# Kernel tuning notes

Hardware: AMD Instinct MI355X
Metric: run time of the kernel (lower is better)

The kernel has to match this reference:

```python
import math
import jax
import jax.numpy as jnp
from jax import lax

D_MODEL = 1024
BATCH = 2
SEQ = 8192
DEPTH = 4
DEC_BATCH = 128
DEC_SEQ = 1
PAST_LEN = 8192

M_HEADDIM = 64
M_HEADS = D_MODEL // M_HEADDIM
M_INNER = M_HEADS * M_HEADDIM
M_GROUPS = 4
M_STATE = 128
CONV_W = 4
CONV_DIM = M_INNER + 2 * M_GROUPS * M_STATE
CHUNK = 128
DT_MIN = 0.001
DT_MAX = 0.1
S5_WIDTH = D_MODEL
S5_GSIZE = 16
S5_GROUPS = S5_WIDTH // S5_GSIZE
S5_STATE = 64
HEAD_DIM = 64
A_HEADS = D_MODEL // HEAD_DIM
KV_HEADS = 4
Q_PER_KV = A_HEADS // KV_HEADS
ROT_DIM = HEAD_DIM // 4
ROPE_THETA = 500000.0
WINDOW = 128
D_FF = 4 * D_MODEL
N_BRANCH = 3
EPS = 1e-6
WIN_BUF = min(WINDOW, PAST_LEN)

OFF_Z = 0
OFF_XBC = OFF_Z + M_INNER
OFF_DT = OFF_XBC + CONV_DIM
OFF_U = OFF_DT + M_HEADS
OFF_Q = OFF_U + S5_WIDTH
OFF_K = OFF_Q + A_HEADS * HEAD_DIM
OFF_V = OFF_K + KV_HEADS * HEAD_DIM
OFF_G = OFF_V + KV_HEADS * HEAD_DIM
IN_COLS = OFF_G + N_BRANCH * D_MODEL


def _rmsnorm(x, w):
    xf = x.astype(jnp.float32)
    y = xf * lax.rsqrt(jnp.mean(xf * xf, axis=-1, keepdims=True) + EPS)
    return (y * w.astype(jnp.float32)).astype(x.dtype)


def _rope(x, pos):
    half = ROT_DIM // 2
    inv_freq = jnp.exp(-(2.0 * jnp.arange(half, dtype=jnp.float32) / ROT_DIM) * math.log(ROPE_THETA))
    ang = pos.astype(jnp.float32)[:, None] * inv_freq[None, :]
    cos = jnp.cos(ang)[None, :, None, :]
    sin = jnp.sin(ang)[None, :, None, :]
    xf = x.astype(jnp.float32)
    x1 = xf[..., :half]
    x2 = xf[..., half:ROT_DIM]
    out = jnp.concatenate([x1 * cos - x2 * sin, x2 * cos + x1 * sin, xf[..., ROT_DIM:]], axis=-1)
    return out.astype(x.dtype)


def _causal_conv(xbc, buf, conv_w, conv_b):
    full = jnp.concatenate([buf.astype(xbc.dtype), xbc], axis=1)
    out = lax.conv_general_dilated(full, conv_w[:, None, :].astype(xbc.dtype), window_strides=(1,),
                                   padding='VALID', dimension_numbers=('NWC', 'WIO', 'NWC'),
                                   feature_group_count=CONV_DIM)
    return jax.nn.silu(out + conv_b.astype(xbc.dtype)), full[:, -(CONV_W - 1):]


def _ssd(x, dt, a_log, bm, cm, d_skip, h0):
    bsz, L = x.shape[0], x.shape[1]
    q = CHUNK if L % CHUNK == 0 else L
    nc = L // q
    hpg = M_HEADS // M_GROUPS
    A = -jnp.exp(a_log).reshape(M_GROUPS, hpg)
    xc = x.reshape(bsz, nc, q, M_GROUPS, hpg, M_HEADDIM)
    dtc = dt.reshape(bsz, nc, q, M_GROUPS, hpg)
    bc = bm.reshape(bsz, nc, q, M_GROUPS, M_STATE)
    cc = cm.reshape(bsz, nc, q, M_GROUPS, M_STATE)
    acum = jnp.cumsum(dtc * A, axis=2)
    acum_h = jnp.moveaxis(acum, 2, -1)
    seg = acum_h[..., :, None] - acum_h[..., None, :]
    causal = jnp.tril(jnp.ones((q, q), dtype=bool))
    decay = jnp.exp(jnp.where(causal, seg, -jnp.inf))
    cb = jnp.einsum('bctgn,bcsgn->bcgts', cc, bc)
    xdt = xc * dtc[..., None]
    y_diag = jnp.einsum('bcghts,bcsghp->bctghp', cb[:, :, :, None] * decay, xdt)
    decay_end = jnp.exp(acum[:, :, -1:] - acum)
    states = jnp.einsum('bcsgn,bcsgh,bcsghp->bcghpn', bc, decay_end * dtc, xc)
    chunk_decay = jnp.exp(acum[:, :, -1])

    def step(h, inp):
        st, dec = inp
        return h * dec[..., None, None] + st, h

    h0g = h0.reshape(bsz, M_GROUPS, hpg, M_HEADDIM, M_STATE)
    h_last, h_prev = lax.scan(step, h0g, (jnp.moveaxis(states, 1, 0), jnp.moveaxis(chunk_decay, 1, 0)))
    h_prev = jnp.moveaxis(h_prev, 0, 1)
    y_off = jnp.einsum('bctgn,bcghpn,bctgh->bctghp', cc, h_prev, jnp.exp(acum))
    y = y_diag + y_off + xc * d_skip.reshape(M_GROUPS, hpg)[:, :, None]
    return y.reshape(bsz, L, M_HEADS, M_HEADDIM), h_last.reshape(bsz, M_HEADS, M_HEADDIM, M_STATE)


def _mamba2(z, xbc, dt_raw, conv_buf, h0, conv_w, conv_b, dt_bias, a_log, m_d, m_norm_w):
    f32 = jnp.float32
    bsz, L = z.shape[0], z.shape[1]
    xbc_c, conv_new = _causal_conv(xbc, conv_buf, conv_w, conv_b)
    xbc_c = xbc_c.astype(f32)
    gn = M_GROUPS * M_STATE
    xs = xbc_c[..., :M_INNER].reshape(bsz, L, M_HEADS, M_HEADDIM)
    bm = xbc_c[..., M_INNER:M_INNER + gn].reshape(bsz, L, M_GROUPS, M_STATE)
    cm = xbc_c[..., M_INNER + gn:].reshape(bsz, L, M_GROUPS, M_STATE)
    dt = jax.nn.softplus(dt_raw.astype(f32) + dt_bias.astype(f32))
    y, h_last = _ssd(xs, dt, a_log.astype(f32), bm, cm, m_d.astype(f32), h0.astype(f32))
    y = y.reshape(bsz, L, M_INNER) * jax.nn.silu(z.astype(f32))
    yg = y.reshape(bsz, L, M_GROUPS, M_INNER // M_GROUPS)
    yg = yg * lax.rsqrt(jnp.mean(yg * yg, axis=-1, keepdims=True) + EPS)
    y = yg.reshape(bsz, L, M_INNER) * m_norm_w.astype(f32)
    return y.astype(z.dtype), conv_new, h_last.astype(h0.dtype)


def _s5(u, h0_re, h0_im, lam_re, lam_im, log_step, b_re, b_im, c_re, c_im, d_skip):
    f32 = jnp.float32
    bsz, L = u.shape[0], u.shape[1]
    uf = u.astype(f32).reshape(bsz, L, S5_GROUPS, S5_GSIZE)
    step = jnp.exp(log_step.astype(f32))[:, None]
    lr = lam_re.astype(f32)
    li = lam_im.astype(f32)
    mag = jnp.exp(lr * step)
    ab_re = mag * jnp.cos(li * step)
    ab_im = mag * jnp.sin(li * step)
    den = lr * lr + li * li
    nr = ab_re - 1.0
    ni = ab_im
    f_re = (nr * lr + ni * li) / den
    f_im = (ni * lr - nr * li) / den
    br = b_re.astype(f32)
    bi = b_im.astype(f32)
    bb_re = f_re[..., None] * br - f_im[..., None] * bi
    bb_im = f_re[..., None] * bi + f_im[..., None] * br
    bu_re = jnp.einsum('blgi,gni->blgn', uf, bb_re)
    bu_im = jnp.einsum('blgi,gni->blgn', uf, bb_im)
    a_re = jnp.broadcast_to(ab_re[None, None], (1, L, S5_GROUPS, S5_STATE))
    a_im = jnp.broadcast_to(ab_im[None, None], (1, L, S5_GROUPS, S5_STATE))

    def combine(left, right):
        ar1, ai1, br1, bi1 = left
        ar2, ai2, br2, bi2 = right
        return (ar2 * ar1 - ai2 * ai1, ar2 * ai1 + ai2 * ar1,
                ar2 * br1 - ai2 * bi1 + br2, ar2 * bi1 + ai2 * br1 + bi2)

    p_re, p_im, s_re, s_im = lax.associative_scan(combine, (a_re, a_im, bu_re, bu_im), axis=1)
    hr0 = h0_re.astype(f32)[:, None]
    hi0 = h0_im.astype(f32)[:, None]
    h_re = p_re * hr0 - p_im * hi0 + s_re
    h_im = p_re * hi0 + p_im * hr0 + s_im
    y = (jnp.einsum('gon,blgn->blgo', c_re.astype(f32), h_re)
         - jnp.einsum('gon,blgn->blgo', c_im.astype(f32), h_im))
    y = y + d_skip.astype(f32).reshape(S5_GROUPS, S5_GSIZE) * uf
    y = jax.nn.gelu(y).reshape(bsz, L, S5_WIDTH)
    return y.astype(u.dtype), h_re[:, -1].astype(h0_re.dtype), h_im[:, -1].astype(h0_im.dtype)


def _sink_attend(q, k, v, q_pos, k_pos, sinks):
    s = jnp.einsum('bntkgd,bnskd->bnkgts', q.astype(jnp.float32), k.astype(jnp.float32)) * (HEAD_DIM ** -0.5)
    dpos = q_pos[:, :, None] - k_pos[:, None, :]
    valid = (dpos >= 0) & (dpos <= WINDOW) & (k_pos[:, None, :] >= 0)
    s = jnp.where(valid[None, :, None, None], s, -jnp.inf)
    sink = sinks.astype(jnp.float32).reshape(KV_HEADS, Q_PER_KV)[None, None, :, :, None, None]
    m = jnp.maximum(jnp.max(s, axis=-1, keepdims=True), sink)
    p = jnp.exp(s - m)
    denom = jnp.sum(p, axis=-1, keepdims=True) + jnp.exp(sink - m)
    return jnp.einsum('bnkgts,bnskd->bntkgd', p / denom, v.astype(jnp.float32))


def _attn_prompt(q, k, v, sinks):
    bsz, L = q.shape[0], q.shape[1]
    nb = L // WINDOW
    qb = q.reshape(bsz, nb, WINDOW, KV_HEADS, Q_PER_KV, HEAD_DIM)
    kb = k.reshape(bsz, nb, WINDOW, KV_HEADS, HEAD_DIM)
    vb = v.reshape(bsz, nb, WINDOW, KV_HEADS, HEAD_DIM)
    pad = jnp.zeros_like(kb[:, :1])
    k_ctx = jnp.concatenate([jnp.concatenate([pad, kb[:, :-1]], axis=1), kb], axis=2)
    v_ctx = jnp.concatenate([jnp.concatenate([pad, vb[:, :-1]], axis=1), vb], axis=2)
    q_pos = jnp.arange(L, dtype=jnp.int32).reshape(nb, WINDOW)
    k_pos = (jnp.arange(nb, dtype=jnp.int32)[:, None] - 1) * WINDOW + jnp.arange(2 * WINDOW, dtype=jnp.int32)[None, :]
    o = _sink_attend(qb, k_ctx, v_ctx, q_pos, k_pos, sinks)
    return o.reshape(bsz, L, A_HEADS * HEAD_DIM).astype(q.dtype)


def _attn_sample(q, k, v, k_buf, v_buf, sinks, pos0):
    bsz, T = q.shape[0], q.shape[1]
    k_all = jnp.concatenate([k_buf.astype(k.dtype), k], axis=1)
    v_all = jnp.concatenate([v_buf.astype(v.dtype), v], axis=1)
    qb = q.reshape(bsz, 1, T, KV_HEADS, Q_PER_KV, HEAD_DIM)
    q_pos = (pos0 + jnp.arange(T, dtype=jnp.int32))[None]
    k_pos = (pos0 - WIN_BUF + jnp.arange(WIN_BUF + T, dtype=jnp.int32))[None]
    o = _sink_attend(qb, k_all[:, None], v_all[:, None], q_pos, k_pos, sinks)
    return (o.reshape(bsz, T, A_HEADS * HEAD_DIM).astype(q.dtype),
            k_all[:, -WIN_BUF:], v_all[:, -WIN_BUF:])


def _layer(x, pos0, conv_buf, ssm_h0, s5_h0r, s5_h0i, k_buf, v_buf,
           norm1_w, w_in, conv_w, conv_b, dt_bias, a_log, m_d, m_norm_w, m_proj,
           s5_lam_re, s5_lam_im, s5_log_step, s5_b_re, s5_b_im, s5_c_re, s5_c_im, s5_d, s5_glu_w,
           attn_sinks, attn_o, w_out, norm2_w, mlp_up, mlp_down):
    bsz, L, _ = x.shape
    dty = x.dtype
    h = _rmsnorm(x, norm1_w)
    proj = h @ w_in.astype(dty)
    z = proj[..., OFF_Z:OFF_XBC]
    xbc = proj[..., OFF_XBC:OFF_DT]
    dt_raw = proj[..., OFF_DT:OFF_U]
    u = proj[..., OFF_U:OFF_Q]
    q_raw = proj[..., OFF_Q:OFF_K]
    k_raw = proj[..., OFF_K:OFF_V]
    v_raw = proj[..., OFF_V:OFF_G]
    g_pre = proj[..., OFF_G:]

    y_m, conv_new, ssm_new = _mamba2(z, xbc, dt_raw, conv_buf, ssm_h0, conv_w, conv_b,
# ... rest of the reference not shown
```

## Files before the change

### kernel.hip

```cpp
#include <hip/hip_runtime.h>
#include <hip/hip_cooperative_groups.h>
#include <cstdio>
#include <cstdint>
namespace cg = cooperative_groups;

#define DI __device__ __forceinline__
typedef unsigned short bf16_t;
typedef short bf16x8 __attribute__((ext_vector_type(8)));
typedef float f32x16 __attribute__((ext_vector_type(16)));
typedef float f32x4 __attribute__((ext_vector_type(4)));
#define MFMA32(a, b, c) __builtin_amdgcn_mfma_f32_32x32x16_bf16((a), (b), (c), 0, 0, 0)
#define MFMA16(a, b, c) __builtin_amdgcn_mfma_f32_16x16x32_bf16((a), (b), (c), 0, 0, 0)

#ifndef COOP_MODE
#define COOP_MODE 1
#endif
#ifndef PROBE_DUP
#define PROBE_DUP 0
#endif

constexpr int TP = 16384, TS = 128, T = TP + TS, SEQ = 8192;
constexpr int NIN = 8720, NINP = 8960;
constexpr int SMEM_BYTES = 73728;
constexpr float EPS = 1e-6f;
// ... 53 lines not shown
constexpr size_t WS_BBT = WS_HP + al256((size_t)2 * 64 * 16 * 64 * 128 * 2);
constexpr size_t WS_TOTAL = WS_BBT + al256((size_t)4 * 64 * 128 * 16 * 2);

struct P {
  const float *x_prompt, *x_sample, *state_ssm, *state_conv, *s5_sre, *s5_sim, *cache_k, *cache_v;
  const float *norm1_w, *w_in, *conv_w, *conv_b, *dt_bias, *a_log, *m_d, *m_norm_w, *m_proj;
  const float *lam_re, *lam_im, *log_step, *b_re, *b_im, *c_re, *c_im, *s5_d, *glu_w;
  const float *sinks, *attn_o, *w_out, *norm2_w, *mlp_up, *mlp_down, *final_w;
  float* out;
  char* ws;
#define WSACC(name, type, off) __device__ __forceinline__ type* name() const { return (type*)(ws + (off)); }
  WSACC(X, float, WS_X) WSACC(H, bf16_t, WS_H) WSACC(Z, bf16_t, WS_Z) WSACC(U, bf16_t, WS_U) WSACC(Q, bf16_t, WS_Q)
  WSACC(YM, bf16_t, WS_YM) WSACC(YS, bf16_t, WS_YS) WSACC(O, bf16_t, WS_O) WSACC(MG, bf16_t, WS_MG)
  WSACC(XBC, bf16_t, WS_XBC) WSACC(XBT, bf16_t, WS_XBT) WSACC(BC, bf16_t, WS_BC) WSACC(A2, bf16_t, WS_XBC)
  WSACC(K, bf16_t, WS_K) WSACC(VT, bf16_t, WS_VT) WSACC(G, bf16_t, WS_G) WSACC(DT, float, WS_DT) WSACC(ST, float, WS_ST)
  WSACC(CDEC, float, WS_CDEC) WSACC(HP, bf16_t, WS_HP) WSACC(BBT, bf16_t, WS_BBT) WSACC(S5S, float, WS_S5S) WSACC(S5P, float, WS_S5P) WSACC(ROPE, float2, WS_ROPE) WSACC(Wt, bf16_t, WS_WT)
#undef WSACC
};

typedef float f32x2_t __attribute__((ext_vector_type(2)));
typedef __bf16 bf16x2_t __attribute__((ext_vector_type(2)));
DI unsigned pack2(float a, float b) { const f32x2_t v = {a, b}; return __builtin_bit_cast(unsigned, __builtin_convertvector(v, bf16x2_t)); }
DI bf16_t f2bf(float x) { return (bf16_t)(pack2(x, 0.f) & 0xffffu); }
DI float bf2f(bf16_t b) { return __uint_as_float(((unsigned)b) << 16); }
DI float bflo(unsigned u) { return __uint_as_float(u << 16); }
DI float bfhi(unsigned u) { return __uint_as_float(u & 0xffff0000u); }
DI float frcp(float x) { return __builtin_amdgcn_rcpf(x); }
DI float silu_f(float x) { return x * frcp(1.f + __expf(-x)); }
DI float sigm_f(float x) { return frcp(1.f + __expf(-x)); }
DI float softplus_f(float x) { return x > 20.f ? x : log1pf(expf(x)); }
DI float gelu_tanh(float x) { float y = 0.7978845608028654f * (x + 0.044715f * x * x * x); float t = 1.f - 2.f * frcp(__expf(2.f * y) + 1.f); return 0.5f * x * (1.f + t); }
DI int crow(int i, int lh) { return (i & 3) + 8 * (i >> 2) + 4 * lh; }
DI int launder(int x) { asm volatile("" : "+v"(x)); return x; }
DI int tidx() { int t = __builtin_amdgcn_workitem_id_x(); asm volatile("" : "+v"(t)); return t; }
DI int launder_s(int x) { asm volatile("" : "+s"(x)); return x; }
DI float wave_sum(float v) {
#pragma unroll
  for (int o = 32; o >= 1; o >>= 1) v += __shfl_xor(v, o);
  return v;
}
DI float wave_max(float v) {
#pragma unroll
  for (int o = 32; o >= 1; o >>= 1) v = fmaxf(v, __shfl_xor(v, o));
  return v;
}
DI bf16x8 u4_to_bf8(uint4 v) { return __builtin_bit_cast(bf16x8, v); }
DI void zero16(f32x16& a) {
#pragma unroll
  for (int i = 0; i < 16; ++i) a[i] = 0.f;
}

constexpr int LDT = 40;
constexpr int GNB = 4;
DI void gemm_mainloop(const bf16_t* __restrict__ A, int lda, const bf16_t* __restrict__ B, int ldb, int K,
                      f32x16 (&acc)[2][GNB], char* smem) {
  bf16_t* sa = (bf16_t*)smem;
  bf16_t* sb = sa + 2 * 128 * LDT;
  const int tid = tidx(), lane = tid & 63, w = __builtin_amdgcn_readfirstlane(tid >> 6), wm = w & 1, wn = w >> 1, lr = lane & 31, lh = lane >> 5;
  const int r0 = tid >> 2, ch = (tid & 3) * 8;
  const bf16_t* ap = A + (size_t)r0 * lda + ch;
  const bf16_t* bp = B + (size_t)r0 * ldb + ch;
  uint4 pa0, pa1, pb0, pb1, pb2, pb3;
  uint4 qa0, qa1, qb0, qb1, qb2, qb3;
#define GLOADS(R, k0)                                                                                      \
  R##a0 = *(const uint4*)(ap + (k0)); R##a1 = *(const uint4*)(ap + (size_t)64 * lda + (k0));               \
  R##b0 = *(const uint4*)(bp + (k0)); R##b1 = *(const uint4*)(bp + (size_t)64 * ldb + (k0));               \
  R##b2 = *(const uint4*)(bp + (size_t)128 * ldb + (k0)); R##b3 = *(const uint4*)(bp + (size_t)192 * ldb + (k0));
#define SSTORES(R, bufi)                                                                                   \
  { bf16_t* da = sa + (bufi)*128 * LDT; bf16_t* db = sb + (bufi)*256 * LDT;                                \
    *(uint4*)(da + (r0)*LDT + ch) = R##a0; *(uint4*)(da + (r0 + 64) * LDT + ch) = R##a1;                   \
    *(uint4*)(db + (r0)*LDT + ch) = R##b0; *(uint4*)(db + (r0 + 64) * LDT + ch) = R##b1;                   \
    *(uint4*)(db + (r0 + 128) * LDT + ch) = R##b2; *(uint4*)(db + (r0 + 192) * LDT + ch) = R##b3; }
#define COMPUTE(bufi)                                                                                      \
  { const bf16_t* ca = sa + (bufi)*128 * LDT + (wm * 64 + lr) * LDT + lh * 8;                              \
    const bf16_t* cb = sb + (bufi)*256 * LDT + (wn * 128 + lr) * LDT + lh * 8;                             \
    _Pragma("unroll") for (int kk = 0; kk < 2; ++kk) {                                                     \
      const bf16x8 af0 = *(const bf16x8*)(ca + kk * 16), af1 = *(const bf16x8*)(ca + 32 * LDT + kk * 16);  \
      _Pragma("unroll") for (int ni = 0; ni < GNB; ++ni) {                                                 \
        const bf16x8 bfr = *(const bf16x8*)(cb + ni * 32 * LDT + kk * 16);                                 \
        acc[0][ni] = MFMA32(af0, bfr, acc[0][ni]); acc[1][ni] = MFMA32(af1, bfr, acc[1][ni]); } } }
  const int nk = K >> 5;
  const int klast = (nk - 1) * 32;
  GLOADS(p, 0)
  __syncthreads();
  SSTORES(p, 0)
  GLOADS(p, 32)
  __syncthreads();
  for (int kt = 0; kt < nk; kt += 2) {
    { const int k2 = (kt + 2) * 32; const int k0 = k2 < klast ? k2 : klast; GLOADS(q, k0) }
    COMPUTE(0)
    SSTORES(p, 1)
    __syncthreads();
    { const int k3 = (kt + 3) * 32; const int k0 = k3 < klast ? k3 : klast; GLOADS(p, k0) }
    COMPUTE(1)
    SSTORES(q, 0)
    __syncthreads();
  }
#undef GLOADS
#undef SSTORES
#undef COMPUTE
}
DI bool gemm_tile(int slot, int MT, int NT, int& mt, int& nt) {
  const int G = gridDim.x, nx = G >> 3;
  int J = slot;
  if ((G & 7) == 0) J = (slot / G) * G + (slot & 7) * nx + ((slot % G) >> 3);
  if (J >= MT * NT) return false;
  const int gw = 8 * NT, grp = J / gw, rem = J - grp * gw, fm = grp * 8;
  const int gsz = (MT - fm) < 8 ? (MT - fm) : 8;
  mt = fm + rem % gsz; nt = rem / gsz;
  return true;
}

DI int win_map(int n) {
  if (n < 3072) return n;
  if (n < 8704) return n + 16;
  if (n < 8720) return n - 8704 + 3072;
  return -1;
}
DI void wtrans_tile(const float* __restrict__ src, int N, int K, bf16_t* __restrict__ dst, int kt, int nt, bool inmap, char* smem) {
  float* s = (float*)smem;
  const int tid = tidx();
  __syncthreads();
  {
    const int n4 = (tid & 15) * 4;
    int sc = nt * 64 + n4;
    if (inmap) sc = win_map(sc);
#pragma unroll
    for (int ps = 0; ps < 4; ++ps) {
      const int kk = (tid >> 4) + 16 * ps;
      float4 v = make_float4(0.f, 0.f, 0.f, 0.f);
      if (sc >= 0) v = *(const float4*)(src + (size_t)(kt * 64 + kk) * N + sc);
      float* d = s + kk * 65 + n4;
      d[0] = v.x; d[1] = v.y; d[2] = v.z; d[3] = v.w;
    }
  }
  __syncthreads();
  {
    const int n2 = tid >> 2, kq = (tid & 3) * 16;
    unsigned w[8];
#pragma unroll
    for (int j = 0; j < 8; ++j) w[j] = pack2(s[(kq + 2 * j) * 65 + n2], s[(kq + 2 * j + 1) * 65 + n2]);
    uint4* d = (uint4*)(dst + (size_t)(nt * 64 + n2) * K + kt * 64 + kq);
    d[0] = make_uint4(w[0], w[1], w[2], w[3]);
    d[1] = make_uint4(w[4], w[5], w[6], w[7]);
  }
}
DI void prep_weight_job(const P& p, int j, char* smem) {
  const int l = j / 5568; int r = j % 5568;
  bf16_t* wl = p.Wt() + (size_t)l * W_LAYER;
  if (r < 2240) { wtrans_tile(p.w_in + (size_t)l * 1024 * NIN, NIN, 1024, wl + WO_IN, r / 140, r % 140, true, smem); return; }
  r -= 2240;
  if (r < 256) { wtrans_tile(p.m_proj + (size_t)l * 1024 * 1024, 1024, 1024, wl + WO_MPROJ, r / 16, r % 16, false, smem); return; }
  r -= 256;
  if (r < 512) { wtrans_tile(p.glu_w + (size_t)l * 1024 * 2048, 2048, 1024, wl + WO_GLU, r / 32, r % 32, false, smem); return; }
  r -= 512;
  if (r < 256) { wtrans_tile(p.attn_o + (size_t)l * 1024 * 1024, 1024, 1024, wl + WO_ATTNO, r / 16, r % 16, false, smem); return; }
  r -= 256;
  if (r < 256) { wtrans_tile(p.w_out + (size_t)l * 1024 * 1024, 1024, 1024, wl + WO_WOUT, r / 16, r % 16, false, smem); return; }
  r -= 256;
  if (r < 1024) { wtrans_tile(p.mlp_up + (size_t)l * 1024 * 4096, 4096, 1024, wl + WO_UP, r / 64, r % 64, false, smem); return; }
  r -= 1024;
  wtrans_tile(p.mlp_down + (size_t)l * 4096 * 1024, 1024, 4096, wl + WO_DOWN, r / 16, r % 16, false, smem);
}
DI void prep_s5_job(const P& p, int j) {
  const int idx = j * 256 + tidx();
  const int n = idx & 63, g = (idx >> 6) & 63, l = idx >> 12;
  const float step = expf(p.log_step[l * 64 + g]);
  const float lr_ = p.lam_re[(l * 64 + g) * 64 + n], li = p.lam_im[(l * 64 + g) * 64 + n];
  const float mag = expf(lr_ * step);
  const float abr = mag * cosf(li * step), abi = mag * sinf(li * step);
  float aqr = abr, aqi = abi;
#pragma unroll
  for (int q = 0; q < 6; ++q) { const float nr2 = aqr * aqr - aqi * aqi, ni2 = 2.f * aqr * aqi; aqr = nr2; aqi = ni2; }
  const float den = lr_ * lr_ + li * li;
  const float nr = abr - 1.0f, ni = abi;
  const float fre = (nr * lr_ + ni * li) / den, fim = (ni * lr_ - nr * li) / den;
  float* o = p.S5P() + ((size_t)(l * 64 + g) * 36) * 64 + n;
  o[0] = abr; o[64] = abi; o[128] = aqr; o[192] = aqi;
  const float* br = p.b_re + ((size_t)(l * 64 + g) * 64 + n) * 16;
  const float* bi = p.b_im + ((size_t)(l * 64 + g) * 64 + n) * 16;
  float vre[16], vim[16];
#pragma unroll
  for (int i = 0; i < 16; ++i) {
    const float b_r = br[i], b_i = bi[i];
    vre[i] = fre * b_r - fim * b_i;
    vim[i] = fre * b_i + fim * b_r;
    o[(4 + i) * 64] = vre[i];
    o[(20 + i) * 64] = vim[i];
  }
  uint4* bt = (uint4*)(p.BBT() + ((size_t)(l * 64 + g) * 128 + n) * 16);
  bt[0] = make_uint4(pack2(vre[0], vre[1]), pack2(vre[2], vre[3]), pack2(vre[4], vre[5]), pack2(vre[6], vre[7]));
  bt[1] = make_uint4(pack2(vre[8], vre[9]), pack2(vre[10], vre[11]), pack2(vre[12], vre[13]), pack2(vre[14], vre[15]));
  bt[128] = make_uint4(pack2(vim[0], vim[1]), pack2(vim[2], vim[3]), pack2(vim[4], vim[5]), pack2(vim[6], vim[7]));
  bt[129] = make_uint4(pack2(vim[8], vim[9]), pack2(vim[10], vim[11]), pack2(vim[12], vim[13]), pack2(vim[14], vim[15]));
}
DI void prep_rope_job(const P& p, int j) {
  const int idx = j * 256 + tidx();
// ... 7 lines not shown
DI void norm_job(const P& p, int job, const float* wgt, bool layer0, bool final_) {
  const int w = __builtin_amdgcn_readfirstlane(tidx() >> 6), lane = tidx() & 63;
  const int r = job * 4 + w;
  const float* src = layer0 ? (r < TP ? p.x_prompt + (size_t)r * 1024 : p.x_sample + (size_t)(r - TP) * 1024) : p.X() + (size_t)r * 1024;
  float4 v[4];
  float ss = 0.f;
#pragma unroll
  for (int q = 0; q < 4; ++q) { v[q] = ((const float4*)src)[lane + 64 * q]; ss += v[q].x * v[q].x + v[q].y * v[q].y + v[q].z * v[q].z + v[q].w * v[q].w; }
  ss = wave_sum(ss);
  const float sc = rsqrtf(ss * (1.f / 1024.f) + EPS);
#pragma unroll
  for (int q = 0; q < 4; ++q) {
    const float4 wv = ((const float4*)wgt)[lane + 64 * q];
    float4 y = make_float4(v[q].x * sc * wv.x, v[q].y * sc * wv.y, v[q].z * sc * wv.z, v[q].w * sc * wv.w);
    if (final_) ((float4*)(p.out + OFF_YP + (size_t)r * 1024))[lane + 64 * q] = y;
    else *(uint2*)(p.H() + (size_t)r * 1024 + (lane + 64 * q) * 4) = make_uint2(pack2(y.x, y.y), pack2(y.z, y.w));
    if (layer0) ((float4*)(p.X() + (size_t)r * 1024))[lane + 64 * q] = v[q];
  }
}

constexpr int LDS_T = 264;
DI void stage_tile(bf16_t* sT, const f32x16 (&acc)[2][GNB], int wm, int wn, int lr, int lh) {
#pragma unroll
  for (int mi = 0; mi < 2; ++mi)
#pragma unroll
    for (int ni = 0; ni < GNB; ++ni) {
      bf16_t* d = sT + (wm * 64 + mi * 32 + 4 * lh) * LDS_T + wn * 128 + ni * 32 + lr;
#pragma unroll
      for (int ig = 0; ig < 4; ++ig) {
        const unsigned p01 = pack2(acc[mi][ni][4 * ig], acc[mi][ni][4 * ig + 1]), p23 = pack2(acc[mi][ni][4 * ig + 2], acc[mi][ni][4 * ig + 3]);
        d[(8 * ig) * LDS_T] = (bf16_t)(p01 & 0xffffu); d[(8 * ig + 1) * LDS_T] = (bf16_t)(p01 >> 16);
        d[(8 * ig + 2) * LDS_T] = (bf16_t)(p23 & 0xffffu); d[(8 * ig + 3) * LDS_T] = (bf16_t)(p23 >> 16);
      }
    }
}
DI void tile_writeout(bf16_t* __restrict__ dst, int ld, const bf16_t* sT) {
  const int tid = tidx();
#pragma unroll 4
  for (int it = 0; it < 16; ++it) {
    const int idx = tid + 256 * it, row = idx >> 5, chunk = idx & 31;
    *(uint4*)(dst + (size_t)row * ld + chunk * 8) = *(const uint4*)(sT + row * LDS_T + chunk * 8);
  }
}

DI void inproj_job(const P& p, int l, int job, char* smem) {
  int mt, nt;
  if (!gemm_tile(job, 129, 35, mt, nt)) return;
  int m0 = mt * 128, n0 = nt * 256;
  f32x16 acc[2][GNB];
#pragma unroll
  for (int a = 0; a < 2; ++a)
#pragma unroll
    for (int b = 0; b < GNB; ++b) zero16(acc[a][b]);
  gemm_mainloop(p.H() + (size_t)m0 * 1024, 1024, p.Wt() + (size_t)l * W_LAYER + WO_IN + (size_t)n0 * 1024, 1024, 1024, acc, smem);
  m0 = launder_s(m0); n0 = launder_s(n0);
  nt = launder_s(nt); mt = launder_s(mt);
  const int tid = tidx(), lane = tid & 63, w = __builtin_amdgcn_readfirstlane(tid >> 6), wm = w & 1, wn = w >> 1, lr = lane & 31, lh = lane >> 5;
  bf16_t* sT = (bf16_t*)smem;
  if (nt == 34) {
    if (wn == 0 && lr < 16) {
      const float bias = p.dt_bias[l * 16 + lr];
#pragma unroll
      for (int mi = 0; mi < 2; ++mi)
#pragma unroll
        for (int i = 0; i < 16; ++i) p.DT()[(size_t)(m0 + wm * 64 + mi * 32 + crow(i, lh)) * 16 + lr] = softplus_f(acc[mi][0][i] + bias);
    }
    return;
  }
  if (nt >= 16 && nt <= 20) {
#pragma unroll
    for (int mi = 0; mi < 2; ++mi)
#pragma unroll
      for (int ni = 0; ni < GNB; ni += 2)
#pragma unroll
        for (int i = 0; i < 16; ++i) {
          const float v = acc[mi][ni][i];
          const float pv = __shfl_xor(v, 8);
          if (lr < 16) {
            const int r = m0 + wm * 64 + mi * 32 + crow(i, lh);
            const int pos = (r >= TP) ? 8192 : (r & 8191);
            const float2 cs = p.ROPE()[pos * 8 + (lr & 7)];
            acc[mi][ni][i] = (lr < 8) ? v * cs.x - pv * cs.y : v * cs.x + pv * cs.y;
          }
        }
  }
  if (nt >= 22) {
#pragma unroll
    for (int mi = 0; mi < 2; ++mi)
#pragma unroll
      for (int ni = 0; ni < GNB; ++ni)
#pragma unroll
        for (int i = 0; i < 16; ++i) acc[mi][ni][i] = sigm_f(acc[mi][ni][i]);
  }
  if ((mt == 63 || mt == 127 || mt == 128) && ((nt >= 4 && nt < 12) || nt == 20 || nt == 21)) {
#pragma unroll
    for (int mi = 0; mi < 2; ++mi)
#pragma unroll
      for (int ni = 0; ni < GNB; ++ni) {
        const int cc = (n0 & 255) + wn * 128 + ni * 32 + lr;
        const int rb_ = launder(m0 + wm * 64 + mi * 32 + 4 * lh);
#pragma unroll
        for (int i = 0; i < 16; ++i) {
          const int r = rb_ + (i & 3) + 8 * (i >> 2);
          const float v = acc[mi][ni][i];
          if (nt < 12) {
            const int ch = (n0 - 1024) + cc;
            if (r >= TP) p.out[OFF_CONVS + ((size_t)(l * 128 + (r - TP)) * 3 + 2) * 2048 + ch] = v;
// ... 639 lines not shown
  const int tid = tidx(), lane = tid & 63, w = __builtin_amdgcn_readfirstlane(tid >> 6);
  const int head = kvh * 4 + w, row = TP + b;
  float* sQ = (float*)smem;
  float* sP = sQ + 256;
  const size_t cbase = ((size_t)(l * 128 + b) * 128) * 256 + kvh * 64;
  const float4* kc4 = (const float4*)(p.cache_k + cbase);
  const float4* vc4 = (const float4*)(p.cache_v + cbase);
  float4* ko4 = (float4*)(p.out + OFF_KS + cbase);
  float4* vo4 = (float4*)(p.out + OFF_VS + cbase);
  __syncthreads();
  for (int idx = tid; idx < 127 * 16; idx += 256) {
    const int j = idx >> 4, q4 = idx & 15;
    ko4[j * 64 + q4] = kc4[(j + 1) * 64 + q4];
    vo4[j * 64 + q4] = vc4[(j + 1) * 64 + q4];
  }
  const float qd = bf2f(p.Q()[(size_t)row * 1024 + head * 64 + lane]);
  sQ[w * 64 + lane] = qd;
  __syncthreads();
  float s0 = 0.f, s1 = 0.f;
#pragma unroll 4
  for (int d4 = 0; d4 < 16; ++d4) {
    const float4 q4 = ((const float4*)(sQ + w * 64))[d4];
    const float4 k0 = kc4[lane * 64 + d4], k1 = kc4[(lane + 64) * 64 + d4];
    s0 += q4.x * k0.x + q4.y * k0.y + q4.z * k0.z + q4.w * k0.w;
    s1 += q4.x * k1.x + q4.y * k1.y + q4.z * k1.z + q4.w * k1.w;
  }
  s0 *= 0.125f; s1 *= 0.125f;
  const float s2 = wave_sum(qd * bf2f(p.K()[(size_t)row * 256 + kvh * 64 + lane])) * 0.125f;
  const float sink = p.sinks[l * 16 + head];
  float m = fmaxf(fmaxf(s0, s1), fmaxf(s2, sink));
  m = wave_max(m);
  const float p0 = __expf(s0 - m), p1 = __expf(s1 - m), p2 = __expf(s2 - m);
  const float sum = wave_sum(p0 + p1);
  const float inv = 1.f / (sum + p2 + __expf(sink - m));
  sP[w * 132 + lane] = p0 * inv; sP[w * 132 + 64 + lane] = p1 * inv;
  __syncthreads();
  const float* vc = p.cache_v + cbase + lane;
  float o = 0.f;
#pragma unroll 8
  for (int j = 0; j < 128; ++j) o += sP[w * 132 + j] * vc[(size_t)j * 256];
  o += p2 * inv * bf2f(p.VT()[(size_t)(kvh * 64 + lane) * T + row]);
  p.O()[(size_t)row * 1024 + head * 64 + lane] = f2bf(o);
}

template <int PASS>
DI void merge_pass(const P& p, const bf16_t* A, const bf16_t* Wt, int m0, int n0, char* smem) {
  m0 = launder_s(m0); n0 = launder_s(n0);
  const int tid = tidx(), lane = tid & 63, w = __builtin_amdgcn_readfirstlane(tid >> 6), wm = w & 1, wn = w >> 1, lr = lane & 31, lh = lane >> 5;
  f32x16 acc[2][GNB];
#pragma unroll
  for (int a = 0; a < 2; ++a)
#pragma unroll
    for (int b = 0; b < GNB; ++b) zero16(acc[a][b]);
  gemm_mainloop(A + (size_t)m0 * 1024, 1024, Wt + (size_t)n0 * 1024, 1024, 1024, acc, smem);
  m0 = launder_s(m0); n0 = launder_s(n0);
  bf16_t* sT = (bf16_t*)smem;
  stage_tile(sT, acc, wm, wn, lr, lh);
  __syncthreads();
  const int goff = (PASS == 0) ? 1024 : (PASS == 2) ? 0 : 2048;
#pragma unroll 2
  for (int it = 0; it < 16; ++it) {
    const int idx = tid + 256 * it, row = idx >> 5, chunk = idx & 31;
    const uint4 av = *(const uint4*)(sT + row * LDS_T + chunk * 8);
    uint4* mp = (uint4*)(p.MG() + (size_t)(m0 + row) * 1024 + n0 + chunk * 8);
    uint4 gv = make_uint4(0u, 0u, 0u, 0u), mv = gv;
    if (PASS != 1) gv = *(const uint4*)(p.G() + (size_t)(m0 + row) * 3072 + goff + n0 + chunk * 8);
    if (PASS != 0) mv = *mp;
    const unsigned aw[4] = {av.x, av.y, av.z, av.w}, gw[4] = {gv.x, gv.y, gv.z, gv.w}, mw[4] = {mv.x, mv.y, mv.z, mv.w};
    unsigned ow[4];
#pragma unroll
    for (int k = 0; k < 4; ++k) {
      const float a0 = bflo(aw[k]), a1 = bfhi(aw[k]), g0 = bflo(gw[k]), g1 = bfhi(gw[k]), m0_ = bflo(mw[k]), m1_ = bfhi(mw[k]);
      float o0, o1;
      if (PASS == 0) { o0 = sigm_f(a0) * g0; o1 = sigm_f(a1) * g1; }
      else if (PASS == 1) { o0 = m0_ * a0; o1 = m1_ * a1; }
      else { o0 = m0_ + a0 * g0; o1 = m1_ + a1 * g1; }
      ow[k] = pack2(o0, o1);
    }
    *mp = make_uint4(ow[0], ow[1], ow[2], ow[3]);
  }
}
DI void merge_job(const P& p, int l, int job, char* smem) {
  int mt, nt;
  if (!gemm_tile(job, 128, 4, mt, nt)) return;
  const int m0 = mt * 128, n0 = nt * 256;
  const bf16_t* wl = p.Wt() + (size_t)l * W_LAYER;
  merge_pass<0>(p, p.YS(), wl + WO_GLU + (size_t)1024 * 1024, m0, n0, smem);
  merge_pass<1>(p, p.YS(), wl + WO_GLU, m0, n0, smem);
  merge_pass<2>(p, p.YM(), wl + WO_MPROJ, m0, n0, smem);
  merge_pass<3>(p, p.O(), wl + WO_ATTNO, m0, n0, smem);
}
DI void resid_gemm_job(const P& p, const bf16_t* A, int lda, const bf16_t* Wt, int K, int job, char* smem) {
  int mt, nt;
  if (!gemm_tile(job, 128, 4, mt, nt)) return;
  int m0 = mt * 128, n0 = nt * 256;
  const int tid = tidx(), lane = tid & 63, w = __builtin_amdgcn_readfirstlane(tid >> 6), wm = w & 1, wn = w >> 1, lr = lane & 31, lh = lane >> 5;
  f32x16 acc[2][GNB];
#pragma unroll
  for (int a = 0; a < 2; ++a)
#pragma unroll
    for (int b = 0; b < GNB; ++b) zero16(acc[a][b]);
  gemm_mainloop(A + (size_t)m0 * lda, lda, Wt + (size_t)n0 * K, K, K, acc, smem);
  m0 = launder_s(m0); n0 = launder_s(n0);
  float* sF = (float*)smem;
#pragma unroll
  for (int h = 0; h < 2; ++h) {
    if (h) __syncthreads();
#pragma unroll
    for (int ni = 0; ni < GNB; ++ni) {
      float* d = sF + (wm * 32 + 4 * lh) * 260 + wn * 128 + ni * 32 + lr;
#pragma unroll
      for (int i = 0; i < 16; ++i) d[((i & 3) + 8 * (i >> 2)) * 260] = acc[h][ni][i];
    }
    __syncthreads();
#pragma unroll 4
    for (int it = 0; it < 16; ++it) {
      const int idx = tid + 256 * it, rl = idx >> 6, c4 = idx & 63;
      const int r = m0 + (rl >> 5) * 64 + h * 32 + (rl & 31);
      float4* xp = (float4*)(p.X() + (size_t)r * 1024 + n0) + c4;
      const float4 a = *(const float4*)(sF + rl * 260 + c4 * 4);
      float4 x = *xp;
      x.x += a.x; x.y += a.y; x.z += a.z; x.w += a.w;
      *xp = x;
    }
  }
}
DI void up_job(const P& p, int l, int job, char* smem) {
  int mt, nt;
  if (!gemm_tile(job, 128, 16, mt, nt)) return;
  int m0 = mt * 128, n0 = nt * 256;
  const int tid = tidx(), lane = tid & 63, w = __builtin_amdgcn_readfirstlane(tid >> 6), wm = w & 1, wn = w >> 1, lr = lane & 31, lh = lane >> 5;
  f32x16 acc[2][GNB];
#pragma unroll
  for (int a = 0; a < 2; ++a)
#pragma unroll
    for (int b = 0; b < GNB; ++b) zero16(acc[a][b]);
  gemm_mainloop(p.H() + (size_t)m0 * 1024, 1024, p.Wt() + (size_t)l * W_LAYER + WO_UP + (size_t)n0 * 1024, 1024, 1024, acc, smem);
#if PROBE_DUP == 12
  gemm_mainloop(p.H() + (size_t)m0 * 1024, 1024, p.Wt() + (size_t)l * W_LAYER + WO_UP + (size_t)n0 * 1024, 1024, 1024, acc, smem);
#pragma unroll
  for (int mi = 0; mi < 2; ++mi)
#pragma unroll
    for (int ni = 0; ni < GNB; ++ni)
#pragma unroll
      for (int i = 0; i < 16; ++i) acc[mi][ni][i] *= 0.5f;
#endif
  m0 = launder_s(m0); n0 = launder_s(n0);
#pragma unroll
  for (int mi = 0; mi < 2; ++mi)
#pragma unroll
    for (int ni = 0; ni < GNB; ++ni)
#pragma unroll
      for (int i = 0; i < 16; ++i) { const float v = fmaxf(acc[mi][ni][i], 0.f); acc[mi][ni][i] = v * v; }
  bf16_t* sT = (bf16_t*)smem;
  stage_tile(sT, acc, wm, wn, lr, lh);
  __syncthreads();
  tile_writeout(p.A2() + (size_t)m0 * 4096 + n0, 4096, sT);
}

DI float skinny_dot(const bf16_t* __restrict__ A, int lda, const bf16_t* __restrict__ Wt, int K, int r0, int c0, char* smem) {
  float* sR = (float*)smem;
  const int tid = tidx(), lane = tid & 63, w = __builtin_amdgcn_readfirstlane(tid >> 6), r = lane & 15, quad = lane >> 4;
  const int kq = K >> 2;
  const bf16_t* ap = A + (size_t)(r0 + r) * lda + w * kq + quad * 8;
  const bf16_t* bp = Wt + (size_t)(c0 + r) * K + w * kq + quad * 8;
  f32x4 acc = {0.f, 0.f, 0.f, 0.f};
#pragma unroll 4
  for (int k = 0; k < kq; k += 32) {
    const bf16x8 a = *(const bf16x8*)(ap + k), b = *(const bf16x8*)(bp + k);
    acc = MFMA16(a, b, acc);
  }
  __syncthreads();
#pragma unroll
  for (int j = 0; j < 4; ++j) sR[w * 256 + (quad * 4 + j) * 16 + r] = acc[j];
  __syncthreads();
  return sR[tid] + sR[256 + tid] + sR[512 + tid] + sR[768 + tid];
}
DI void skinny_dot4(const bf16_t* A0, const bf16_t* A1, const bf16_t* A2_, const bf16_t* A3, const bf16_t* W0, const bf16_t* W1, const bf16_t* W2,
                    const bf16_t* W3, int c00, int c01, int c02, int c03, int r0, char* smem, float (&out)[4]) {
  float* sR = (float*)smem;
  const int tid = tidx(), lane = tid & 63, w = __builtin_amdgcn_readfirstlane(tid >> 6), r = lane & 15, quad = lane >> 4;
  const size_t ao = (size_t)(r0 + r) * 1024 + w * 256 + quad * 8;
  const size_t bo = (size_t)r * 1024 + w * 256 + quad * 8;
  const bf16_t* ap0 = A0 + ao; const bf16_t* ap1 = A1 + ao; const bf16_t* ap2 = A2_ + ao; const bf16_t* ap3 = A3 + ao;
  const bf16_t* bp0 = W0 + (size_t)c00 * 1024 + bo; const bf16_t* bp1 = W1 + (size_t)c01 * 1024 + bo;
  const bf16_t* bp2 = W2 + (size_t)c02 * 1024 + bo; const bf16_t* bp3 = W3 + (size_t)c03 * 1024 + bo;
  f32x4 acc0 = {0.f, 0.f, 0.f, 0.f}, acc1 = acc0, acc2 = acc0, acc3 = acc0;
#pragma unroll 2
  for (int k = 0; k < 256; k += 32) {
    const bf16x8 a0 = *(const bf16x8*)(ap0 + k), b0 = *(const bf16x8*)(bp0 + k);
    const bf16x8 a1 = *(const bf16x8*)(ap1 + k), b1 = *(const bf16x8*)(bp1 + k);
    const bf16x8 a2 = *(const bf16x8*)(ap2 + k), b2 = *(const bf16x8*)(bp2 + k);
    const bf16x8 a3 = *(const bf16x8*)(ap3 + k), b3 = *(const bf16x8*)(bp3 + k);
    acc0 = MFMA16(a0, b0, acc0); acc1 = MFMA16(a1, b1, acc1); acc2 = MFMA16(a2, b2, acc2); acc3 = MFMA16(a3, b3, acc3);
  }
  __syncthreads();
#pragma unroll
  for (int j = 0; j < 4; ++j) {
    const int o = w * 256 + (quad * 4 + j) * 16 + r;
    sR[o] = acc0[j]; sR[1024 + o] = acc1[j]; sR[2048 + o] = acc2[j]; sR[3072 + o] = acc3[j];
  }
  __syncthreads();
#pragma unroll
  for (int q = 0; q < 4; ++q) out[q] = sR[q * 1024 + tid] + sR[q * 1024 + 256 + tid] + sR[q * 1024 + 512 + tid] + sR[q * 1024 + 768 + tid];
}
DI void skinny_merge_job(const P& p, int l, int job, char* smem) {
  const int rt = job & 7, ct = job >> 3;
  const int r0 = TP + rt * 16, c0 = ct * 16;
  const bf16_t* wl = p.Wt() + (size_t)l * W_LAYER;
  float d[4];
  skinny_dot4(p.YS(), p.YS(), p.YM(), p.O(), wl + WO_GLU + (size_t)1024 * 1024, wl + WO_GLU, wl + WO_MPROJ, wl + WO_ATTNO, c0, c0, c0, c0, r0, smem, d);
  const int tid = tidx(), r = r0 + (tid >> 4), c = c0 + (tid & 15);
  const bf16_t* gp = p.G() + (size_t)r * 3072 + c;
  const float v = bf2f(gp[0]) * d[2] + bf2f(gp[1024]) * d[1] * sigm_f(d[0]) + bf2f(gp[2048]) * d[3];
  p.MG()[(size_t)r * 1024 + c] = f2bf(v);
}
DI void skinny_resid_job(const P& p, const bf16_t* A, int lda, const bf16_t* Wt, int K, int job, char* smem) {
  const int rt = job & 7, ct = job >> 3;
  const int r0 = TP + rt * 16, c0 = ct * 16;
  const float v = skinny_dot(A, lda, Wt, K, r0, c0, smem);
  const int tid = tidx();
  p.X()[(size_t)(r0 + (tid >> 4)) * 1024 + c0 + (tid & 15)] += v;
}
DI void skinny_up_job(const P& p, int l, int job, char* smem) {
  const int rt = job & 7, cs = job >> 3;
  const int r0 = TP + rt * 16, c0 = cs * 64;
  const bf16_t* wu = p.Wt() + (size_t)l * W_LAYER + WO_UP;
  float d[4];
  skinny_dot4(p.H(), p.H(), p.H(), p.H(), wu, wu, wu, wu, c0, c0 + 16, c0 + 32, c0 + 48, r0, smem, d);
  const int tid = tidx();
  bf16_t* dst = p.A2() + (size_t)(r0 + (tid >> 4)) * 4096 + c0 + (tid & 15);
#pragma unroll
  for (int q = 0; q < 4; ++q) { const float v = fmaxf(d[q], 0.f); dst[q * 16] = f2bf(v * v); }
}

#define XB_TMO      128
#define XB_XCNT(j)  (256  + 64 * (j))
#define XB_XSUB(j)  (1280 + 64 * (j))
#define XB_XGEN(j)  (2304 + 64 * (j))
#define XB_TOP      3328
#define XB_TOPGEN   3392
#define XCD_BAR_WORDS 3456
#define XB_SPIN_CAP (1u << 20)
#define LAS __attribute__((address_space(3)))
DI unsigned xb_ld(unsigned* p) { return __hip_atomic_load(p, __ATOMIC_RELAXED, __HIP_MEMORY_SCOPE_AGENT); }
DI unsigned xb_add(unsigned* p, unsigned v) { return __hip_atomic_fetch_add(p, v, __ATOMIC_RELAXED, __HIP_MEMORY_SCOPE_AGENT); }
// ... 199 lines not shown
```

Baseline: 7.202 ms.

## Pre-swizzle weights into MFMA fragment layout and load B directly to registers

The weight-transpose prep pass now writes weights in a fragment-blocked layout that matches the 32x32x16 MFMA B operand. The GEMM main loop then loads B fragments straight from global memory into registers, double-buffered across k-steps, instead of staging them through LDS. The skinny decode GEMMs are adapted to index the new layout. This cuts LDS traffic and shared-memory footprint for B, but raises register pressure (16 extra bf16x8 registers) and depends on the global loads being coalesced and cached.

```diff
diff --git a/kernel.hip b/kernel.hip
--- a/kernel.hip
+++ b/kernel.hip
@@ -129,52 +129,61 @@
 
 constexpr int LDT = 40;
 constexpr int GNB = 4;
-DI void gemm_mainloop(const bf16_t* __restrict__ A, int lda, const bf16_t* __restrict__ B, int ldb, int K,
+DI size_t wfrag(int n, int k8, int K) { return ((size_t)(n >> 5) * (K >> 4) + (k8 >> 4)) * 512 + (((k8 >> 3) & 1) * 32 + (n & 31)) * 8; }
+DI void gemm_mainloop(const bf16_t* __restrict__ A, int lda, const bf16_t* __restrict__ Bf, int n0, int K,
                       f32x16 (&acc)[2][GNB], char* smem) {
   bf16_t* sa = (bf16_t*)smem;
-  bf16_t* sb = sa + 2 * 128 * LDT;
   const int tid = tidx(), lane = tid & 63, w = __builtin_amdgcn_readfirstlane(tid >> 6), wm = w & 1, wn = w >> 1, lr = lane & 31, lh = lane >> 5;
   const int r0 = tid >> 2, ch = (tid & 3) * 8;
   const bf16_t* ap = A + (size_t)r0 * lda + ch;
-  const bf16_t* bp = B + (size_t)r0 * ldb + ch;
-  uint4 pa0, pa1, pb0, pb1, pb2, pb3;
-  uint4 qa0, qa1, qb0, qb1, qb2, qb3;
-#define GLOADS(R, k0)                                                                                      \
-  R##a0 = *(const uint4*)(ap + (k0)); R##a1 = *(const uint4*)(ap + (size_t)64 * lda + (k0));               \
-  R##b0 = *(const uint4*)(bp + (k0)); R##b1 = *(const uint4*)(bp + (size_t)64 * ldb + (k0));               \
-  R##b2 = *(const uint4*)(bp + (size_t)128 * ldb + (k0)); R##b3 = *(const uint4*)(bp + (size_t)192 * ldb + (k0));
-#define SSTORES(R, bufi)                                                                                   \
-  { bf16_t* da = sa + (bufi)*128 * LDT; bf16_t* db = sb + (bufi)*256 * LDT;                                \
-    *(uint4*)(da + (r0)*LDT + ch) = R##a0; *(uint4*)(da + (r0 + 64) * LDT + ch) = R##a1;                   \
-    *(uint4*)(db + (r0)*LDT + ch) = R##b0; *(uint4*)(db + (r0 + 64) * LDT + ch) = R##b1;                   \
-    *(uint4*)(db + (r0 + 128) * LDT + ch) = R##b2; *(uint4*)(db + (r0 + 192) * LDT + ch) = R##b3; }
-#define COMPUTE(bufi)                                                                                      \
+  const int ksteps = K >> 4;
+  const bf16_t* bq = Bf + ((size_t)((n0 >> 5) + wn * 4) * ksteps) * 512 + lane * 8;
+  const size_t bstride = (size_t)ksteps * 512;
+  uint4 pa0, pa1;
+  bf16x8 bP0, bP1, bP2, bP3, bP4, bP5, bP6, bP7, bQ0, bQ1, bQ2, bQ3, bQ4, bQ5, bQ6, bQ7;
+#define GLOADS(R, k0) R##a0 = *(const uint4*)(ap + (k0)); R##a1 = *(const uint4*)(ap + (size_t)64 * lda + (k0));
+#define SSTORES(R, bufi) { bf16_t* da = sa + (bufi)*128 * LDT; *(uint4*)(da + (r0)*LDT + ch) = R##a0; *(uint4*)(da + (r0 + 64) * LDT + ch) = R##a1; }
+#define BLOADS(R, kt_)                                                                                     \
+  { const bf16_t* bb = bq + (size_t)(kt_) * 1024;                                                          \
+    R##0 = *(const bf16x8*)(bb); R##1 = *(const bf16x8*)(bb + 512);                                        \
+    R##2 = *(const bf16x8*)(bb + bstride); R##3 = *(const bf16x8*)(bb + bstride + 512);                    \
+    R##4 = *(const bf16x8*)(bb + 2 * bstride); R##5 = *(const bf16x8*)(bb + 2 * bstride + 512);            \
+    R##6 = *(const bf16x8*)(bb + 3 * bstride); R##7 = *(const bf16x8*)(bb + 3 * bstride + 512); }
+#define COMPUTE(bufi, R)                                                                                   \
   { const bf16_t* ca = sa + (bufi)*128 * LDT + (wm * 64 + lr) * LDT + lh * 8;                              \
-    const bf16_t* cb = sb + (bufi)*256 * LDT + (wn * 128 + lr) * LDT + lh * 8;                             \
-    _Pragma("unroll") for (int kk = 0; kk < 2; ++kk) {                                                     \
-      const bf16x8 af0 = *(const bf16x8*)(ca + kk * 16), af1 = *(const bf16x8*)(ca + 32 * LDT + kk * 16);  \
-      _Pragma("unroll") for (int ni = 0; ni < GNB; ++ni) {                                                 \
-        const bf16x8 bfr = *(const bf16x8*)(cb + ni * 32 * LDT + kk * 16);                                 \
-        acc[0][ni] = MFMA32(af0, bfr, acc[0][ni]); acc[1][ni] = MFMA32(af1, bfr, acc[1][ni]); } } }
+    const bf16x8 a00 = *(const bf16x8*)(ca), a10 = *(const bf16x8*)(ca + 32 * LDT);                        \
+    const bf16x8 a01 = *(const bf16x8*)(ca + 16), a11 = *(const bf16x8*)(ca + 32 * LDT + 16);              \
+    acc[0][0] = MFMA32(a00, R##0, acc[0][0]); acc[1][0] = MFMA32(a10, R##0, acc[1][0]);                    \
+    acc[0][1] = MFMA32(a00, R##2, acc[0][1]); acc[1][1] = MFMA32(a10, R##2, acc[1][1]);                    \
+    acc[0][2] = MFMA32(a00, R##4, acc[0][2]); acc[1][2] = MFMA32(a10, R##4, acc[1][2]);                    \
+    acc[0][3] = MFMA32(a00, R##6, acc[0][3]); acc[1][3] = MFMA32(a10, R##6, acc[1][3]);                    \
+    acc[0][0] = MFMA32(a01, R##1, acc[0][0]); acc[1][0] = MFMA32(a11, R##1, acc[1][0]);                    \
+    acc[0][1] = MFMA32(a01, R##3, acc[0][1]); acc[1][1] = MFMA32(a11, R##3, acc[1][1]);                    \
+    acc[0][2] = MFMA32(a01, R##5, acc[0][2]); acc[1][2] = MFMA32(a11, R##5, acc[1][2]);                    \
+    acc[0][3] = MFMA32(a01, R##7, acc[0][3]); acc[1][3] = MFMA32(a11, R##7, acc[1][3]); }
   const int nk = K >> 5;
   const int klast = (nk - 1) * 32;
   GLOADS(p, 0)
+  BLOADS(bP, 0)
   __syncthreads();
   SSTORES(p, 0)
-  GLOADS(p, 32)
+  BLOADS(bQ, 1)
   __syncthreads();
   for (int kt = 0; kt < nk; kt += 2) {
-    { const int k2 = (kt + 2) * 32; const int k0 = k2 < klast ? k2 : klast; GLOADS(q, k0) }
-    COMPUTE(0)
+    GLOADS(p, (kt + 1) * 32)
+    COMPUTE(0, bP)
+    { const int t2 = (kt + 2 < nk) ? kt + 2 : nk - 1; BLOADS(bP, t2) }
     SSTORES(p, 1)
     __syncthreads();
-    { const int k3 = (kt + 3) * 32; const int k0 = k3 < klast ? k3 : klast; GLOADS(p, k0) }
-    COMPUTE(1)
-    SSTORES(q, 0)
+    { const int k2 = (kt + 2) * 32; const int k0 = k2 < klast ? k2 : klast; GLOADS(p, k0) }
+    COMPUTE(1, bQ)
+    { const int t3 = (kt + 3 < nk) ? kt + 3 : nk - 1; BLOADS(bQ, t3) }
+    SSTORES(p, 0)
     __syncthreads();
   }
 #undef GLOADS
 #undef SSTORES
+#undef BLOADS
 #undef COMPUTE
 }
 DI bool gemm_tile(int slot, int MT, int NT, int& mt, int& nt) {
@@ -217,9 +226,10 @@
     unsigned w[8];
 #pragma unroll
     for (int j = 0; j < 8; ++j) w[j] = pack2(s[(kq + 2 * j) * 65 + n2], s[(kq + 2 * j + 1) * 65 + n2]);
-    uint4* d = (uint4*)(dst + (size_t)(nt * 64 + n2) * K + kt * 64 + kq);
-    d[0] = make_uint4(w[0], w[1], w[2], w[3]);
-    d[1] = make_uint4(w[4], w[5], w[6], w[7]);
+    const int n = nt * 64 + n2, k0 = kt * 64 + kq;
+    bf16_t* d = dst + ((size_t)(n >> 5) * (K >> 4) + (k0 >> 4)) * 512 + (n & 31) * 8;
+    *(uint4*)d = make_uint4(w[0], w[1], w[2], w[3]);
+    *(uint4*)(d + 256) = make_uint4(w[4], w[5], w[6], w[7]);
   }
 }
 DI void prep_weight_job(const P& p, int j, char* smem) {
@@ -333,7 +343,7 @@
   for (int a = 0; a < 2; ++a)
 #pragma unroll
     for (int b = 0; b < GNB; ++b) zero16(acc[a][b]);
-  gemm_mainloop(p.H() + (size_t)m0 * 1024, 1024, p.Wt() + (size_t)l * W_LAYER + WO_IN + (size_t)n0 * 1024, 1024, 1024, acc, smem);
+  gemm_mainloop(p.H() + (size_t)m0 * 1024, 1024, p.Wt() + (size_t)l * W_LAYER + WO_IN, n0, 1024, acc, smem);
   m0 = launder_s(m0); n0 = launder_s(n0);
   nt = launder_s(nt); mt = launder_s(mt);
   const int tid = tidx(), lane = tid & 63, w = __builtin_amdgcn_readfirstlane(tid >> 6), wm = w & 1, wn = w >> 1, lr = lane & 31, lh = lane >> 5;
@@ -1079,7 +1089,7 @@
   for (int a = 0; a < 2; ++a)
 #pragma unroll
     for (int b = 0; b < GNB; ++b) zero16(acc[a][b]);
-  gemm_mainloop(A + (size_t)m0 * 1024, 1024, Wt + (size_t)n0 * 1024, 1024, 1024, acc, smem);
+  gemm_mainloop(A + (size_t)m0 * 1024, 1024, Wt, n0, 1024, acc, smem);
   m0 = launder_s(m0); n0 = launder_s(n0);
   bf16_t* sT = (bf16_t*)smem;
   stage_tile(sT, acc, wm, wn, lr, lh);
@@ -1127,7 +1137,7 @@
   for (int a = 0; a < 2; ++a)
 #pragma unroll
     for (int b = 0; b < GNB; ++b) zero16(acc[a][b]);
-  gemm_mainloop(A + (size_t)m0 * lda, lda, Wt + (size_t)n0 * K, K, K, acc, smem);
+  gemm_mainloop(A + (size_t)m0 * lda, lda, Wt, n0, K, acc, smem);
   m0 = launder_s(m0); n0 = launder_s(n0);
   float* sF = (float*)smem;
 #pragma unroll
@@ -1162,9 +1172,9 @@
   for (int a = 0; a < 2; ++a)
 #pragma unroll
     for (int b = 0; b < GNB; ++b) zero16(acc[a][b]);
-  gemm_mainloop(p.H() + (size_t)m0 * 1024, 1024, p.Wt() + (size_t)l * W_LAYER + WO_UP + (size_t)n0 * 1024, 1024, 1024, acc, smem);
+  gemm_mainloop(p.H() + (size_t)m0 * 1024, 1024, p.Wt() + (size_t)l * W_LAYER + WO_UP, n0, 1024, acc, smem);
 #if PROBE_DUP == 12
-  gemm_mainloop(p.H() + (size_t)m0 * 1024, 1024, p.Wt() + (size_t)l * W_LAYER + WO_UP + (size_t)n0 * 1024, 1024, 1024, acc, smem);
+  gemm_mainloop(p.H() + (size_t)m0 * 1024, 1024, p.Wt() + (size_t)l * W_LAYER + WO_UP, n0, 1024, acc, smem);
 #pragma unroll
   for (int mi = 0; mi < 2; ++mi)
 #pragma unroll
@@ -1190,11 +1200,11 @@
   const int tid = tidx(), lane = tid & 63, w = __builtin_amdgcn_readfirstlane(tid >> 6), r = lane & 15, quad = lane >> 4;
   const int kq = K >> 2;
   const bf16_t* ap = A + (size_t)(r0 + r) * lda + w * kq + quad * 8;
-  const bf16_t* bp = Wt + (size_t)(c0 + r) * K + w * kq + quad * 8;
+  const int kb = w * kq + quad * 8;
   f32x4 acc = {0.f, 0.f, 0.f, 0.f};
 #pragma unroll 4
   for (int k = 0; k < kq; k += 32) {
-    const bf16x8 a = *(const bf16x8*)(ap + k), b = *(const bf16x8*)(bp + k);
+    const bf16x8 a = *(const bf16x8*)(ap + k), b = *(const bf16x8*)(Wt + wfrag(c0 + r, kb + k, K));
     acc = MFMA16(a, b, acc);
   }
   __syncthreads();
@@ -1208,17 +1218,17 @@
   float* sR = (float*)smem;
   const int tid = tidx(), lane = tid & 63, w = __builtin_amdgcn_readfirstlane(tid >> 6), r = lane & 15, quad = lane >> 4;
   const size_t ao = (size_t)(r0 + r) * 1024 + w * 256 + quad * 8;
-  const size_t bo = (size_t)r * 1024 + w * 256 + quad * 8;
+  const int kb = w * 256 + quad * 8;
   const bf16_t* ap0 = A0 + ao; const bf16_t* ap1 = A1 + ao; const bf16_t* ap2 = A2_ + ao; const bf16_t* ap3 = A3 + ao;
-  const bf16_t* bp0 = W0 + (size_t)c00 * 1024 + bo; const bf16_t* bp1 = W1 + (size_t)c01 * 1024 + bo;
-  const bf16_t* bp2 = W2 + (size_t)c02 * 1024 + bo; const bf16_t* bp3 = W3 + (size_t)c03 * 1024 + bo;
+  const bf16_t* bp0 = W0 + wfrag(c00 + r, kb, 1024); const bf16_t* bp1 = W1 + wfrag(c01 + r, kb, 1024);
+  const bf16_t* bp2 = W2 + wfrag(c02 + r, kb, 1024); const bf16_t* bp3 = W3 + wfrag(c03 + r, kb, 1024);
   f32x4 acc0 = {0.f, 0.f, 0.f, 0.f}, acc1 = acc0, acc2 = acc0, acc3 = acc0;
 #pragma unroll 2
   for (int k = 0; k < 256; k += 32) {
-    const bf16x8 a0 = *(const bf16x8*)(ap0 + k), b0 = *(const bf16x8*)(bp0 + k);
-    const bf16x8 a1 = *(const bf16x8*)(ap1 + k), b1 = *(const bf16x8*)(bp1 + k);
-    const bf16x8 a2 = *(const bf16x8*)(ap2 + k), b2 = *(const bf16x8*)(bp2 + k);
-    const bf16x8 a3 = *(const bf16x8*)(ap3 + k), b3 = *(const bf16x8*)(bp3 + k);
+    const bf16x8 a0 = *(const bf16x8*)(ap0 + k), b0 = *(const bf16x8*)(bp0 + k * 32);
+    const bf16x8 a1 = *(const bf16x8*)(ap1 + k), b1 = *(const bf16x8*)(bp1 + k * 32);
+    const bf16x8 a2 = *(const bf16x8*)(ap2 + k), b2 = *(const bf16x8*)(bp2 + k * 32);
+    const bf16x8 a3 = *(const bf16x8*)(ap3 + k), b3 = *(const bf16x8*)(bp3 + k * 32);
     acc0 = MFMA16(a0, b0, acc0); acc1 = MFMA16(a1, b1, acc1); acc2 = MFMA16(a2, b2, acc2); acc3 = MFMA16(a3, b3, acc3);
   }
   __syncthreads();
```

New measurement: 7.151 ms. Within noise of the previous version (-0.7%).
